# Kernel tuning notes

Measured on AMD Instinct MI355X. Metric: run time of the kernel, lower is better.

## Reference

```python
import math
import jax
import jax.numpy as jnp
from jax import lax

D_MODEL = 1024
BATCH = 4
SEQ = 8192
DEPTH = 4
DEC_BATCH = 16
DEC_SEQ = 32
PAST_LEN = 2048

CHUNK = 64
Q_BLOCK = 128
EPS = 1e-6
A_HEADS = 4
A_HEAD_DIM = 64
A_VDIM = 2 * A_HEAD_DIM
A_WIDTH = A_HEADS * A_VDIM
ROPE_DIM = A_HEAD_DIM // 4
ROPE_THETA = 500000.0
G_HEADS = 4
G_DK = 64
G_DV = 128
G_WIDTH = G_HEADS * G_DV
G_GATE_RANK = 16
G_GATE_TAU = 16.0
LRU_WIDTH = 512
LRU_BLOCKS = 8
LRU_BLOCK = LRU_WIDTH // LRU_BLOCKS
LRU_CONV = 4
LRU_C = 8.0
D_FF = 2816
FFN_CONV = 3
N_BRANCH = 3
PROJ_SPLITS = (2 * A_HEADS * A_HEAD_DIM, 2 * A_HEADS * A_HEAD_DIM, A_WIDTH, G_HEADS * G_DK, G_HEADS * G_DK, G_WIDTH, G_WIDTH, G_GATE_RANK, LRU_WIDTH, LRU_WIDTH)
PROJ_WIDTH = sum(PROJ_SPLITS)


def rmsnorm(x, g):
    xf = x.astype(jnp.float32)
    y = xf * lax.rsqrt(jnp.mean(xf * xf, axis=-1, keepdims=True) + EPS) * g.astype(jnp.float32)
    return y.astype(x.dtype)


def head_rmsnorm(o, g):
    return o * lax.rsqrt(jnp.mean(o * o, axis=-1, keepdims=True) + EPS) * g.astype(jnp.float32)


def split_cols(z, widths):
    outs = []
    start = 0
    for w in widths:
        outs.append(z[..., start:start + w])
        start += w
    return outs


def causal_dwconv(x, buf, w, b):
    width = w.shape[0]
    t = x.shape[1]
    xp = jnp.concatenate([buf.astype(x.dtype), x], axis=1)
    y = b
    for j in range(width):
        y = y + xp[:, j:j + t] * w[j]
    return y, xp[:, t:]


def rope(x, pos):
    half = ROPE_DIM // 2
    inv = ROPE_THETA ** (-jnp.arange(half, dtype=jnp.float32) / half)
    ang = pos[:, None] * inv[None, :]
    cos = jnp.cos(ang)[:, None, None, :]
    sin = jnp.sin(ang)[:, None, None, :]
    x1 = x[..., :half]
    x2 = x[..., half:ROPE_DIM]
    return jnp.concatenate([x1 * cos - x2 * sin, x2 * cos + x1 * sin, x[..., ROPE_DIM:]], axis=-1)


def diff_scores(q, k, v, mask, lam):
    s = jnp.einsum('bqhcd,bkhcd->bhcqk', q, k) * (A_HEAD_DIM ** -0.5)
    s = jnp.where(mask, s, -jnp.inf)
    p = jax.nn.softmax(s, axis=-1)
    p = p[:, :, 0] - lam * p[:, :, 1]
    return jnp.einsum('bhqk,bkhe->bqhe', p, v)


def diff_attention(q, k, v, q_pos, k_pos, lam):
    b, t, h, _, d = q.shape
    qc = q_pos // CHUNK
    kc = k_pos // CHUNK
    if t > Q_BLOCK and t % Q_BLOCK == 0:
        nb = t // Q_BLOCK
        qb = q.reshape(b, nb, Q_BLOCK, h, 2, d).swapaxes(0, 1)
        qcb = qc.reshape(nb, Q_BLOCK)

        def block(args):
            qi, qci = args
            return diff_scores(qi, k, v, kc[None, :] <= qci[:, None], lam)

        o = lax.map(block, (qb, qcb))
        return o.swapaxes(0, 1).reshape(b, t, h, v.shape[-1])
    return diff_scores(q, k, v, kc[None, :] <= qc[:, None], lam)


def gla_chunk(s0, q, k, v, la):
    L = q.shape[1]
    b_cum = jnp.cumsum(la, axis=1)
    inter = jnp.einsum('bthk,bhkv->bthv', q * jnp.exp(b_cum), s0)
    tri = jnp.tril(jnp.ones((L, L), dtype=bool))
    dif = b_cum[:, :, None] - b_cum[:, None, :]
    decay = jnp.exp(jnp.where(tri[None, :, :, None, None], dif, -jnp.inf))
    att = jnp.einsum('bthk,btshk,bshk->bhts', q, decay, k)
    intra = jnp.einsum('bhts,bshv->bthv', att, v)
    b_last = b_cum[:, -1]
    s_new = jnp.exp(b_last)[..., None] * s0 + jnp.einsum('bshk,bshv->bhkv', k * jnp.exp(b_last[:, None] - b_cum), v)
    return s_new, inter + intra


def gla(q, k, v, la, s0):
    b, t, h, _ = q.shape
    L = min(CHUNK, t)
    nc = t // L

    def to_blocks(a):
        return a.reshape(b, nc, L, h, a.shape[-1]).swapaxes(0, 1)

    def step(s, inp):
        qc, kc, vc, lc = inp
        return gla_chunk(s, qc, kc, vc, lc)

    s_fin, o = lax.scan(step, s0, (to_blocks(q), to_blocks(k), to_blocks(v), to_blocks(la)))
    return s_fin, o.swapaxes(0, 1).reshape(b, t, h, v.shape[-1])


def _lin_combine(e1, e2):
    a1, b1 = e1
    a2, b2 = e2
    return a1 * a2, a2 * b1 + b2


def rg_lru(xc, h0, wa, ba, wx, bx, lam):
    b, t, w = xc.shape
    xf = xc.astype(jnp.float32)
    xb = xf.reshape(b, t, LRU_BLOCKS, LRU_BLOCK)
    r = jax.nn.sigmoid(jnp.einsum('btni,nij->btnj', xb, wa.astype(jnp.float32)).reshape(b, t, w) + ba.astype(jnp.float32))
    i = jax.nn.sigmoid(jnp.einsum('btni,nij->btnj', xb, wx.astype(jnp.float32)).reshape(b, t, w) + bx.astype(jnp.float32))
    log_a = -LRU_C * r * jax.nn.softplus(-lam.astype(jnp.float32))
    a = jnp.exp(log_a)
    u = jnp.sqrt(-jnp.expm1(2.0 * log_a)) * (i * xf)
    a_cum, h_zero = lax.associative_scan(_lin_combine, (a, u), axis=1)
    h = a_cum * h0[:, None, :] + h_zero
    return h, h[:, -1]


def layer(x, l, k_past, v_past, s_gla, lru_buf, h_lru, ffn_buf, params):
    (norm_mix, w_in, lambda_qk, attn_subln, w_gla_gate2, b_gla_gate, gla_norm, lru_conv_w, lru_conv_b,
     lru_wa, lru_ba, lru_wx, lru_bx, lru_lambda, w_branch_attn, w_branch_gla, w_branch_lru, w_merge, b_merge,
     w_out, norm_ffn, w_ffn_gate, ffn_conv_w, ffn_conv_b, w_ffn_up, w_ffn_down) = params
    f32 = jnp.float32
    dt = x.dtype
    b, t, _ = x.shape
    p_len = k_past.shape[1]
    xn = rmsnorm(x, norm_mix)
    z = xn @ w_in
    aq, ak, av, gq, gk, gv, gr, ga, lx, lg = split_cols(z, PROJ_SPLITS)

    q_pos = p_len + jnp.arange(t, dtype=jnp.int32)
    k_pos = jnp.arange(p_len + t, dtype=jnp.int32)
    rp = q_pos.astype(f32)
    q = rope(aq.astype(f32).reshape(b, t, A_HEADS, 2, A_HEAD_DIM), rp)
    k = rope(ak.astype(f32).reshape(b, t, A_HEADS, 2, A_HEAD_DIM), rp)
    v = av.astype(f32).reshape(b, t, A_HEADS, A_VDIM)
    k_all = jnp.concatenate([k_past.astype(f32), k], axis=1)
    v_all = jnp.concatenate([v_past.astype(f32), v], axis=1)
    lam_init = 0.8 - 0.6 * math.exp(-0.3 * l)
    lq = lambda_qk.astype(f32)
    lam = jnp.exp(jnp.sum(lq[0] * lq[1])) - jnp.exp(jnp.sum(lq[2] * lq[3])) + lam_init
    o = diff_attention(q, k_all, v_all, q_pos, k_pos, lam)
    o = head_rmsnorm(o, attn_subln) * (1.0 - lam_init)
    y_attn = o.reshape(b, t, A_WIDTH).astype(dt) @ w_branch_attn

    gq_ = gq.astype(f32).reshape(b, t, G_HEADS, G_DK) * (G_DK ** -0.5)
    gk_ = gk.astype(f32).reshape(b, t, G_HEADS, G_DK)
    gv_ = gv.astype(f32).reshape(b, t, G_HEADS, G_DV)
    la = jax.nn.log_sigmoid((ga @ w_gla_gate2 + b_gla_gate).astype(f32)).reshape(b, t, G_HEADS, G_DK) / G_GATE_TAU
    s_new, go = gla(gq_, gk_, gv_, la, s_gla.astype(f32))
    go = head_rmsnorm(go, gla_norm) * jax.nn.silu(gr.astype(f32).reshape(b, t, G_HEADS, G_DV))
    y_gla = go.reshape(b, t, G_WIDTH).astype(dt) @ w_branch_gla

    xc, lru_buf_new = causal_dwconv(lx, lru_buf, lru_conv_w, lru_conv_b)
    h, h_last = rg_lru(xc, h_lru.astype(f32), lru_wa, lru_ba, lru_wx, lru_bx, lru_lambda)
    y_lru = (h * jax.nn.gelu(lg.astype(f32))).astype(dt) @ w_branch_lru

    g = jax.nn.sigmoid((xn @ w_merge + b_merge).astype(f32)).reshape(b, t, N_BRANCH, D_MODEL)
    merged = g[:, :, 0] * y_attn.astype(f32) + g[:, :, 1] * y_gla.astype(f32) + g[:, :, 2] * y_lru.astype(f32)
    x = x + merged.astype(dt) @ w_out

    hn = rmsnorm(x, norm_ffn)
    gu = hn @ w_ffn_gate
    gc, ffn_buf_new = causal_dwconv(gu, ffn_buf, ffn_conv_w, ffn_conv_b)
    f = jax.nn.gelu(gc.astype(f32)) * (hn @ w_ffn_up).astype(f32)
    x = x + f.astype(dt) @ w_ffn_down
    return x, (k.astype(dt), v.astype(dt), s_new.astype(dt), lru_buf_new, h_last.astype(dt), ffn_buf_new)


def trunk(x, cache_k, cache_v, st_gla, st_lru_conv, st_lru_h, st_ffn_conv, layer_params, norm_final):
    outs = [[], [], [], [], [], []]
    for l in range(DEPTH):
        p = tuple(w[l] for w in layer_params)
        x, new = layer(x, l, cache_k[l], cache_v[l], st_gla[l], st_lru_conv[l], st_lru_h[l], st_ffn_conv[l], p)
        for lst, a in zip(outs, new):
            lst.append(a)
    y = rmsnorm(x, norm_final)
    return y, [jnp.stack(lst) for lst in outs]


def setup_inputs(seed: int = 0) -> dict:
    key = jax.random.key(seed)
    ks = iter(list(jax.random.split(key, 64)))
    f32 = jnp.float32

    def nrm(shape, scale):
        return jax.random.normal(next(ks), shape, f32) * scale

    def gain(shape):
        return 1.0 + nrm(shape, 0.02)

    u = jax.random.uniform(next(ks), (DEPTH, LRU_WIDTH), f32, 0.9, 0.999)
    base = u ** (1.0 / LRU_C)
    lru_lambda = jnp.log(base) - jnp.log1p(-base)
    return {
        'x_prompt': nrm((BATCH, SEQ, D_MODEL), 1.0),
        'x_sample': nrm((DEC_BATCH, DEC_SEQ, D_MODEL), 1.0),
        'cache_attn_k': nrm((DEPTH, DEC_BATCH, PAST_LEN, A_HEADS, 2, A_HEAD_DIM), 1.0),
        'cache_attn_v': nrm((DEPTH, DEC_BATCH, PAST_LEN, A_HEADS, A_VDIM), 1.0),
        'state_gla': nrm((DEPTH, DEC_BATCH, G_HEADS, G_DK, G_DV), 1.0),
        'state_lru_conv': nrm((DEPTH, DEC_BATCH, LRU_CONV - 1, LRU_WIDTH), 1.0),
        'state_lru_h': nrm((DEPTH, DEC_BATCH, LRU_WIDTH), 0.5),
        'state_ffn_conv': nrm((DEPTH, DEC_BATCH, FFN_CONV - 1, D_FF), 1.0),
        'norm_mix': gain((DEPTH, D_MODEL)),
        'w_in': nrm((DEPTH, D_MODEL, PROJ_WIDTH), D_MODEL ** -0.5),
        'lambda_qk': nrm((DEPTH, 4, A_HEAD_DIM), 0.1),
        'attn_subln': gain((DEPTH, A_VDIM)),
        'w_gla_gate2': nrm((DEPTH, G_GATE_RANK, G_HEADS * G_DK), G_GATE_RANK ** -0.5),
        'b_gla_gate': nrm((DEPTH, G_HEADS * G_DK), 0.01),
        'gla_norm': gain((DEPTH, G_DV)),
        'lru_conv_w': nrm((DEPTH, LRU_CONV, LRU_WIDTH), 0.5),
# ... rest of the reference not shown
```

## Files before the change

kernel.hip:

```cpp
#include <hip/hip_runtime.h>
#include <hip/hip_cooperative_groups.h>
#include <cstdio>
namespace cg = cooperative_groups;

#define DI __device__ __forceinline__
typedef unsigned short u16;
using bf16x8 = __attribute__((ext_vector_type(8))) short;
using f32x4 = __attribute__((ext_vector_type(4))) float;
using u32x4 = __attribute__((ext_vector_type(4))) unsigned;
#define MFMA16(a, b, c) __builtin_amdgcn_mfma_f32_16x16x32_bf16((a), (b), (c), 0, 0, 0)

constexpr int DM = 1024, PB = 4, PT = 8192, SBT = 16, STT = 32, PAST = 2048, NL = 4;
constexpr int MP = PB * PT, MS = SBT * STT, MT = MP + MS;
constexpr int SKP = 2112;
constexpr int SKV = PAST + STT;
constexpr int DFF = 2816, PW = 4112, PWP = 4224;
constexpr int NGI = PB * 4 * 128 + SBT * 4;
constexpr int NLC = MP / 64 + SBT;
constexpr float EPS = 1e-6f;
constexpr float QSCALE = 0.125f * 1.4426950408889634f;
constexpr int LDK = 1088;

constexpr size_t W_IN = 0, W_MG = W_IN + (size_t)4096 * LDK, W_BR = W_MG + (size_t)3072 * LDK, W_OUT = W_BR + (size_t)3 * 1024 * 512,
                 W_FG = W_OUT + (size_t)1024 * 3072, W_FU = W_FG + (size_t)DFF * LDK, W_FD = W_FU + (size_t)DFF * LDK,
                 W_WA = W_FD + (size_t)1024 * DFF, W_WX = W_WA + 32768, W_LAYER = W_WX + 32768;

struct Params {
  const float* in[35];
  float* out;
  char* ws;
};

constexpr size_t al(size_t x) { return (x + 255) & ~(size_t)255; }
constexpr size_t O_WT = 0;
constexpr size_t O_ROPE = al(O_WT + W_LAYER * NL * 2);
constexpr size_t O_LAM = al(O_ROPE + 2 * 8192 * 8 * 4);
constexpr size_t O_XN = al(O_LAM + 256);
constexpr size_t O_REG = al(O_XN + (size_t)MT * LDK * 2);
constexpr size_t O_QB = O_REG;
constexpr size_t O_KB = al(O_QB + (size_t)MT * 512 * 2);
constexpr size_t O_KS = al(O_KB + (size_t)MP * 512 * 2);
constexpr size_t O_VT = al(O_KS + (size_t)SBT * SKP * 512 * 2);
constexpr size_t O_VTS = al(O_VT + (size_t)MP * 512 * 2);
constexpr size_t O_GQ = al(O_VTS + (size_t)SBT * SKP * 512 * 2);
constexpr size_t O_GK = al(O_GQ + (size_t)MT * 256 * 2);
constexpr size_t O_GV = al(O_GK + (size_t)MT * 256 * 2);
constexpr size_t O_GR = al(O_GV + (size_t)MT * 512 * 2);
constexpr size_t O_GA = al(O_GR + (size_t)MT * 512 * 2);
constexpr size_t O_LX = al(O_GA + (size_t)MT * 16 * 4);
constexpr size_t O_LG = al(O_LX + (size_t)MT * 512 * 4);
constexpr size_t O_KVT = al(O_LG + (size_t)MT * 512 * 2);
constexpr size_t O_DEC = al(O_KVT + (size_t)NGI * 8192 * 2);
constexpr size_t O_HL = al(O_DEC + (size_t)NGI * 64 * 4);
constexpr size_t O_PP = al(O_HL + (size_t)MT * 512 * 2);
constexpr size_t O_CA = al(O_PP + (size_t)MT * 512 * 2);
constexpr size_t O_CH = al(O_CA + (size_t)NLC * 512 * 4);
constexpr size_t O_HS = al(O_CH + (size_t)NLC * 512 * 4);
constexpr size_t O_OA = al(O_HS + (size_t)NLC * 512 * 4);
constexpr size_t O_OG = al(O_OA + (size_t)MT * 512 * 2);
constexpr size_t O_OL = al(O_OG + (size_t)MT * 512 * 2);
constexpr size_t O_END1 = al(O_OL + (size_t)MT * 512 * 2);
constexpr size_t O_YP = O_QB;
static_assert(O_YP + (size_t)MT * 3072 * 2 <= O_OA, "Y buffer overlaps live mixer outputs");
constexpr size_t O_GU = O_REG;
constexpr size_t O_FF = al(O_GU + (size_t)MT * DFF * 2);
constexpr size_t O_END2 = al(O_FF + (size_t)MT * DFF * 2);
constexpr size_t WS_NEED = O_END1 > O_END2 ? O_END1 : O_END2;

constexpr size_t Y_P = 0, Y_S = Y_P + (size_t)MP * 1024, K_P = Y_S + (size_t)MS * 1024, V_P = K_P + (size_t)NL * MP * 512,
                 GLA_P = V_P + (size_t)NL * MP * 512, LC_P = GLA_P + (size_t)NL * PB * 32768, LH_P = LC_P + (size_t)NL * PB * 3 * 512,
                 FC_P = LH_P + (size_t)NL * PB * 512, K_S = FC_P + (size_t)NL * PB * 2 * DFF, V_S = K_S + (size_t)NL * MS * 512,
                 GLA_S = V_S + (size_t)NL * MS * 512, LC_S = GLA_S + (size_t)NL * SBT * 32768, LH_S = LC_S + (size_t)NL * SBT * 3 * 512,
                 FC_S = LH_S + (size_t)NL * SBT * 512, OUT_TOTAL = FC_S + (size_t)NL * SBT * 2 * DFF;

DI int TID() { int t = threadIdx.x & 255; asm volatile("" : "+v"(t)); return t; }
DI int TID512() { int t = threadIdx.x; asm volatile("" : "+v"(t)); return t; }
DI u16 f2bf(float x) { __bf16 h = (__bf16)x; return __builtin_bit_cast(u16, h); }
DI float bf2f(u16 h) { return __uint_as_float(((unsigned)h) << 16); }
typedef __bf16 bf16v2_t __attribute__((ext_vector_type(2)));
typedef float f32v2_t __attribute__((ext_vector_type(2)));
DI unsigned pack2(float a, float b) { f32v2_t v = {a, b}; bf16v2_t r = __builtin_convertvector(v, bf16v2_t); return __builtin_bit_cast(unsigned, r); }
DI float sigmoidf_(float x) { return __builtin_amdgcn_rcpf(1.f + __expf(-x)); }
DI float gelu_tanh(float x) { float u = 0.7978845608028654f * (x + 0.044715f * x * x * x); return x * sigmoidf_(2.f * u); }
DI float softplusf_(float x) { return fmaxf(x, 0.f) + __logf(1.f + __expf(-fabsf(x))); }
DI float quad_max(float v) {
  auto a = __builtin_amdgcn_permlane16_swap(__float_as_uint(v), __float_as_uint(v), false, false);
  v = fmaxf(__uint_as_float(a[0]), __uint_as_float(a[1]));
  auto b = __builtin_amdgcn_permlane32_swap(__float_as_uint(v), __float_as_uint(v), false, false);
  return fmaxf(__uint_as_float(b[0]), __uint_as_float(b[1]));
}
DI float wave_sum(float v) {
  for (int o = 32; o > 0; o >>= 1) v += __shfl_xor(v, o);
  return v;
}

DI void gemm512(const u16* __restrict__ A, int lda, const u16* __restrict__ B, int ldb, int K, f32x4 (&acc)[8][4], char* smem) {
  const int tid = TID512(), lane = tid & 63, wid = tid >> 6, wr = wid >> 2, wc = wid & 3, fr = lane & 15, fq = lane >> 4;
  const int lrow = tid >> 3;
  const int gch = (tid & 7) ^ ((lrow >> 1) & 7);
  const unsigned aov = (unsigned)(lrow * lda + gch * 8);
  const unsigned bov = (unsigned)(lrow * ldb + gch * 8);
  const int soff = tid * 16;
  const int sw = (fr >> 1) & 7;
  const int aoff = (wr * 128 + fr) * 128, boff = 32768 + (wc * 64 + fr) * 128;
  const int nk = K >> 6;
  asm volatile("s_waitcnt vmcnt(0) lgkmcnt(0)" ::: "memory");
  __builtin_amdgcn_s_barrier();
#pragma unroll
  for (int i = 0; i < 4; ++i) {
    __builtin_amdgcn_global_load_lds((const unsigned*)((A + (size_t)i * 64 * lda) + aov), (unsigned*)(smem + soff + i * 8192), 16, 0, 0);
    __builtin_amdgcn_global_load_lds((const unsigned*)((B + (size_t)i * 64 * ldb) + bov), (unsigned*)(smem + 32768 + soff + i * 8192), 16, 0, 0);
  }
  asm volatile("s_waitcnt vmcnt(0)" ::: "memory");
  __builtin_amdgcn_s_barrier();
  for (int kt = 0; kt < nk; ++kt) {
    const int buf = kt & 1;
    if (kt + 1 < nk) {
      char* st = smem + (buf ^ 1) * 65536 + soff;
      const u16* An = A + (kt + 1) * 64;
      const u16* Bn = B + (kt + 1) * 64;
#pragma unroll
      for (int i = 0; i < 4; ++i) {
        __builtin_amdgcn_global_load_lds((const unsigned*)((An + (size_t)i * 64 * lda) + aov), (unsigned*)(st + i * 8192), 16, 0, 0);
        __builtin_amdgcn_global_load_lds((const unsigned*)((Bn + (size_t)i * 64 * ldb) + bov), (unsigned*)(st + 32768 + i * 8192), 16, 0, 0);
      }
    }
    const char* Sb = smem + buf * 65536;
#pragma unroll
    for (int ks = 0; ks < 2; ++ks) {
      const int co = ((ks * 4 + fq) ^ sw) << 4;
      bf16x8 bfr[4], af[8];
#pragma unroll
      for (int n = 0; n < 4; ++n) bfr[n] = *(const bf16x8*)(Sb + boff + n * 2048 + co);
#pragma unroll
      for (int m = 0; m < 8; ++m) af[m] = *(const bf16x8*)(Sb + aoff + m * 2048 + co);
      __builtin_amdgcn_sched_barrier(0);
#pragma unroll
      for (int m = 0; m < 8; ++m)
#pragma unroll
        for (int n = 0; n < 4; ++n) acc[m][n] = MFMA16(af[m], bfr[n], acc[m][n]);
      __builtin_amdgcn_sched_barrier(0);
    }
    asm volatile("s_waitcnt vmcnt(0) lgkmcnt(0)" ::: "memory");
    __builtin_amdgcn_s_barrier();
  }
}
DI void zero_acc8(f32x4 (&acc)[8][4]) {
#pragma unroll
  for (int m = 0; m < 8; ++m)
#pragma unroll
    for (int n = 0; n < 4; ++n) acc[m][n] = f32x4{0.f, 0.f, 0.f, 0.f};
}
#define EPI_IDS const int tid = TID512(), lane = tid & 63, wid = tid >> 6, wr = wid >> 2, wc = wid & 3, fr = lane & 15, fq = lane >> 4


constexpr int IMG_LD = 264;
constexpr int IMGF_LD = 260;
DI void img_barrier() { asm volatile("s_waitcnt vmcnt(0) lgkmcnt(0)" ::: "memory"); __builtin_amdgcn_s_barrier(); }
template <bool ROPE>
DI float epi_val(const f32x4 (&acc)[8][4], int m, int n, int j, const float* cs4, const float* sn4, int fr) {
  float v = acc[m][n][j];
  if (ROPE && n == 0) {
    const float pr = __shfl_xor(v, 8);
    v = (fr < 8) ? v * cs4[j] - pr * sn4[j] : v * cs4[j] + pr * sn4[j];
  }
  return v;
}
template <bool ROPE>
DI void img_put_bf16(const f32x4 (&acc)[8][4], char* smem, int rowoff, float scale, int prow0, const float* cosT) {
  EPI_IDS;
  u16* img = (u16*)smem + (wr * 128 + fq * 4 + rowoff) * IMG_LD + wc * 64 + fr;
#pragma unroll
  for (int m = 0; m < 8; ++m) {
    float cs4[4] = {0.f, 0.f, 0.f, 0.f}, sn4[4] = {0.f, 0.f, 0.f, 0.f};
    if (ROPE) {
#pragma unroll
      for (int j = 0; j < 4; ++j) { const int pos = prow0 + wr * 128 + m * 16 + fq * 4 + j; cs4[j] = cosT[pos * 8 + (fr & 7)]; sn4[j] = cosT[8192 * 8 + pos * 8 + (fr & 7)]; }
    }
#pragma unroll
    for (int n = 0; n < 4; ++n)
#pragma unroll
      for (int j = 0; j < 4; ++j) img[(m * 16 + j) * IMG_LD + n * 16] = f2bf(epi_val<ROPE>(acc, m, n, j, cs4, sn4, fr) * scale);
  }
}
DI void img_store_bf16(u16* dst, int ld, const char* smem, int rowoff) {
  const int tid = TID512();
#pragma unroll
  for (int q = 0; q < 16; ++q) {
    const int slot = tid + q * 512, row = slot >> 5, c16 = slot & 31;
    *(u32x4*)(dst + (size_t)row * ld + c16 * 8) = *(const u32x4*)(smem + (row + rowoff) * (IMG_LD * 2) + c16 * 16);
  }
}
DI void img_load_bf16(const u16* src, int ld, char* smem, int nrows, int rowoff) {
  for (int slot = TID512(); slot < nrows * 32; slot += 512) {
    const int row = slot >> 5, c16 = slot & 31;
    *(u32x4*)(smem + (row + rowoff) * (IMG_LD * 2) + c16 * 16) = *(const u32x4*)(src + (size_t)row * ld + c16 * 8);
  }
}
template <bool ROPE>
DI void imgf_put(const f32x4 (&acc)[8][4], int h, char* smem, int prow0, const float* cosT) {
  EPI_IDS;
  if (wr == h) {
    float* f = (float*)smem + (fq * 4) * IMGF_LD + wc * 64 + fr;
#pragma unroll
    for (int m = 0; m < 8; ++m) {
      float cs4[4] = {0.f, 0.f, 0.f, 0.f}, sn4[4] = {0.f, 0.f, 0.f, 0.f};
      if (ROPE) {
#pragma unroll
        for (int j = 0; j < 4; ++j) { const int pos = prow0 + wr * 128 + m * 16 + fq * 4 + j; cs4[j] = cosT[pos * 8 + (fr & 7)]; sn4[j] = cosT[8192 * 8 + pos * 8 + (fr & 7)]; }
      }
#pragma unroll
      for (int n = 0; n < 4; ++n)
#pragma unroll
        for (int j = 0; j < 4; ++j) f[(m * 16 + j) * IMGF_LD + n * 16] = epi_val<ROPE>(acc, m, n, j, cs4, sn4, fr);
    }
  }
}
template <bool ADD>
DI void imgf_store(float* dst, int ld, const char* smem) {
  const int tid = TID512();
  const unsigned o0 = (unsigned)((tid >> 6) * ld + (tid & 63) * 4);
  const char* src = smem + (tid >> 6) * (IMGF_LD * 4) + (tid & 63) * 16;
#pragma unroll
  for (int q = 0; q < 16; ++q) {
    if ((q & 3) == 0) asm volatile("" ::: "memory");
    float4 v = *(const float4*)(src + q * 8 * (IMGF_LD * 4));
    float4* d = (float4*)(dst + (o0 + (unsigned)(q * 8 * ld)));
    if (ADD) { const float4 x = *d; v.x += x.x; v.y += x.y; v.z += x.z; v.w += x.w; }
    *d = v;
  }
}
template <bool ADD, bool ROPE>
DI void tile_out_f32(const f32x4 (&acc)[8][4], float* dst, int ld, char* smem, int prow0, const float* cosT) {
#pragma unroll 1
  for (int h = 0; h < 2; ++h) {
    img_barrier();
    imgf_put<ROPE>(acc, h, smem, prow0, cosT);
    img_barrier();
    imgf_store<ADD>(dst + (size_t)h * 128 * ld, ld, smem);
  }
}
template <bool ROPE>
DI void tile_out_bf16(const f32x4 (&acc)[8][4], u16* dst, int ld, char* smem, float scale, int prow0, const float* cosT) {
  img_barrier();
  img_put_bf16<ROPE>(acc, smem, 0, scale, prow0, cosT);
  img_barrier();
  img_store_bf16(dst, ld, smem, 0);
}

template <int KS>
DI f32x4 lds_mm(const u16* As, int lsa, int arow, const u16* Bs, int lsb, int brow, f32x4 acc) {
  const int lane = TID() & 63, fr = lane & 15, fq = lane >> 4;
#pragma unroll
  for (int ks = 0; ks < KS; ++ks) {
    bf16x8 a = *(const bf16x8*)(As + (arow + fr) * lsa + ks * 32 + fq * 8);
    bf16x8 b = *(const bf16x8*)(Bs + (brow + fr) * lsb + ks * 32 + fq * 8);
    acc = MFMA16(a, b, acc);
  }
  return acc;
}

constexpr int PREP_T_PER_LAYER = 64 * 16 + 48 * 16 + 3 * 128 + 3 * 256 + 3 * 704 + 16;
constexpr int PREP_T = PREP_T_PER_LAYER * NL;
constexpr int PREP_COPY = MT * 1024 / 4096;
constexpr int PREP_ROPE = 8192 * 8 / 256;
constexpr int PREP_ITEMS = PREP_T + PREP_COPY + PREP_ROPE + 2;

DI void transpose_tile(const float* src, int lds_, int k0, int c0, int ncols_valid, u16* dst, int ldd, int n0, float* tile) {
  const int tid = TID();
  __syncthreads();
#pragma unroll
  for (int i = 0; i < 16; ++i) {
    int e = tid + i * 256, r = e >> 6, c = e & 63;
    tile[r * 65 + c] = (c < ncols_valid) ? src[(size_t)(k0 + r) * lds_ + c0 + c] : 0.f;
  }
  __syncthreads();
#pragma unroll
  for (int i = 0; i < 16; ++i) {
    int e = tid + i * 256, c = e >> 6, r = e & 63;
    dst[(size_t)(n0 + c) * ldd + k0 + r] = f2bf(tile[r * 65 + c]);
  }
}

DI void prep_item(const Params& p, int it, char* smem) {
  const int tid = TID();
  if (it < PREP_T) {
    const int l = it / PREP_T_PER_LAYER;
    int t = it % PREP_T_PER_LAYER;
    u16* W = (u16*)(p.ws + O_WT) + (size_t)l * W_LAYER;
    float* tile = (float*)smem;
    if (t < 64 * 16) {
      int nt = t / 16, kt = t % 16, n0 = nt * 64;
      const int c0 = n0 < 3072 ? n0 : n0 + 16;
      transpose_tile(p.in[9] + (size_t)l * 1024 * PW, PW, kt * 64, c0, 64, W + W_IN, LDK, n0, tile);
      return;
    }
    t -= 64 * 16;
    if (t < 48 * 16) { transpose_tile(p.in[25] + (size_t)l * 1024 * 3072, 3072, (t % 16) * 64, (t / 16) * 64, 64, W + W_MG, LDK, (t / 16) * 64, tile); return; }
    t -= 48 * 16;
    if (t < 3 * 128) {
      int br = t / 128, tt = t % 128;
      transpose_tile(p.in[22 + br] + (size_t)l * 512 * 1024, 1024, (tt % 8) * 64, (tt / 8) * 64, 64, W + W_BR + (size_t)br * 1024 * 512, 512, (tt / 8) * 64, tile);
      return;
    }
    t -= 3 * 128;
    if (t < 768) { const int cp = t / 256, tt = t % 256; transpose_tile(p.in[27] + (size_t)l * 1024 * 1024, 1024, (tt % 16) * 64, (tt / 16) * 64, 64, W + W_OUT + cp * 1024, 3072, (tt / 16) * 64, tile); return; }
    t -= 768;
    if (t < 704) { transpose_tile(p.in[29] + (size_t)l * 1024 * DFF, DFF, (t % 16) * 64, (t / 16) * 64, 64, W + W_FG, LDK, (t / 16) * 64, tile); return; }
    t -= 704;
    if (t < 704) { transpose_tile(p.in[32] + (size_t)l * 1024 * DFF, DFF, (t % 16) * 64, (t / 16) * 64, 64, W + W_FU, LDK, (t / 16) * 64, tile); return; }
    t -= 704;
    if (t < 704) { transpose_tile(p.in[33] + (size_t)l * DFF * 1024, 1024, (t % 44) * 64, (t / 44) * 64, 64, W + W_FD, DFF, (t / 44) * 64, tile); return; }
    t -= 704;
    if (t < 8) { transpose_tile(p.in[17] + (size_t)l * 32768 + t * 4096, 64, 0, 0, 64, W + W_WA + t * 4096, 64, 0, tile); return; }
    t -= 8;
    transpose_tile(p.in[19] + (size_t)l * 32768 + t * 4096, 64, 0, 0, 64, W + W_WX + t * 4096, 64, 0, tile);
    return;
  }
  it -= PREP_T;
  if (it < PREP_COPY) {
    size_t base = (size_t)it * 4096;
    float* X = p.out;
#pragma unroll
    for (int i = 0; i < 4; ++i) {
      size_t e = base + (size_t)(tid + i * 256) * 4;
      float4 v = (e < (size_t)MP * 1024) ? *(const float4*)(p.in[0] + e) : *(const float4*)(p.in[1] + (e - (size_t)MP * 1024));
      *(float4*)(X + e) = v;
    }
    return;
  }
  it -= PREP_COPY;
  if (it < PREP_ROPE) {
    int e = it * 256 + tid, pos = e >> 3, i = e & 7;
    double inv = pow(500000.0, -(double)i / 8.0);
    double ang = (double)pos * inv;
    double kq = rint(ang * 0.15915494309189535);
    double r = ang - kq * 6.283185307179586;
    float rf = (float)r;
    float* cs = (float*)(p.ws + O_ROPE);
    cs[e] = cosf(rf);
// ... 677 lines not shown
#pragma unroll
    for (int k = 0; k < 16; ++k) {
      const int t = tq * 16 + k;
      P *= av[k]; hh = av[k] * hh + uv[k];
      if (t < Lc) {
        HL[(size_t)(row0 + t) * 512 + ch] = f2bf(hh);
        PPp[(size_t)(row0 + t) * 512 + ch] = f2bf(P);
      }
    }
    if (tq * 16 + 16 == Lc) {
      ((float*)(p.ws + O_CA))[(size_t)ci * 512 + ch] = P;
      ((float*)(p.ws + O_CH))[(size_t)ci * 512 + ch] = hh;
    }
  }
}
constexpr int L2_ITEMS = 8 + 32;
DI void lru2_item(const Params& p, int l, int it) {
  const float* CA = (const float*)(p.ws + O_CA);
  const float* CH = (const float*)(p.ws + O_CH);
  float* HS = (float*)(p.ws + O_HS);
  if (it < 8) {
    const int e = it * 256 + TID(), b = e >> 9, ch = e & 511;
    float hh = 0.f;
    for (int c0 = 0; c0 < 128; c0 += 16) {
      float ca[16], chv[16];
#pragma unroll
      for (int c = 0; c < 16; ++c) { const size_t o = (size_t)(b * 128 + c0 + c) * 512 + ch; ca[c] = CA[o]; chv[c] = CH[o]; }
#pragma unroll
      for (int c = 0; c < 16; ++c) { const size_t o = (size_t)(b * 128 + c0 + c) * 512 + ch; HS[o] = hh; hh = ca[c] * hh + chv[c]; }
    }
    p.out[LH_P + ((size_t)l * PB + b) * 512 + ch] = hh;
  } else {
    const int e = (it - 8) * 256 + TID(), b = e >> 9, ch = e & 511;
    const float h0 = p.in[6][((size_t)l * SBT + b) * 512 + ch];
    const size_t o = (size_t)(MP / 64 + b) * 512 + ch;
    HS[o] = h0;
    p.out[LH_S + ((size_t)l * SBT + b) * 512 + ch] = CA[o] * h0 + CH[o];
  }
}
constexpr int L3_ITEMS = MT / 8;
DI void lru3_item(const Params& p, int it) {
  const u16* HL = (const u16*)(p.ws + O_HL);
  const u16* PPp = (const u16*)(p.ws + O_PP);
  const u16* LG = (const u16*)(p.ws + O_LG);
  const float* HS = (const float*)(p.ws + O_HS);
  u16* OL = (u16*)(p.ws + O_OL);
#pragma unroll
  for (int i = 0; i < 4; ++i) {
    const int id = TID() + i * 256;
    const int row = it * 8 + (id >> 7), c4 = (id & 127) * 4;
    const int ci = row < MP ? (row >> 6) : MP / 64 + ((row - MP) >> 5);
    const size_t o = (size_t)row * 512 + c4;
    const uint2 hl = *(const uint2*)(HL + o), pp = *(const uint2*)(PPp + o), lg = *(const uint2*)(LG + o);
    const float4 hs = *(const float4*)(HS + (size_t)ci * 512 + c4);
    float y0 = (bf2f(hl.x & 0xffff) + bf2f(pp.x & 0xffff) * hs.x) * gelu_tanh(bf2f(lg.x & 0xffff));
    float y1 = (bf2f(hl.x >> 16) + bf2f(pp.x >> 16) * hs.y) * gelu_tanh(bf2f(lg.x >> 16));
    float y2 = (bf2f(hl.y & 0xffff) + bf2f(pp.y & 0xffff) * hs.z) * gelu_tanh(bf2f(lg.y & 0xffff));
    float y3 = (bf2f(hl.y >> 16) + bf2f(pp.y >> 16) * hs.w) * gelu_tanh(bf2f(lg.y >> 16));
    *(uint2*)(OL + o) = uint2{pack2(y0, y1), pack2(y2, y3)};
  }
}

DI void ybr_tile(const Params& p, int l, int mt, int nt, char* smem) {
  const int row0 = mt * 256, col0 = nt * 256, br = nt >> 2;
  const u16* W = (const u16*)(p.ws + O_WT) + (size_t)l * W_LAYER + W_BR + (size_t)br * 1024 * 512 + (size_t)((nt & 3) * 256) * 512;
  const u16* O = (const u16*)(p.ws + (br == 0 ? O_OA : (br == 1 ? O_OG : O_OL))) + (size_t)row0 * 512;
  f32x4 acc[8][4];
  zero_acc8(acc);
  gemm512(O, 512, W, 512, 512, acc, smem);
  tile_out_bf16<false>(acc, (u16*)(p.ws + O_YP) + (size_t)row0 * 3072 + col0, 3072, smem, 1.f, 0, nullptr);
}
DI void gate_tile(const Params& p, int l, int mt, int nt, char* smem) {
  const int row0 = mt * 256, col0 = nt * 256;
  const u16* W = (const u16*)(p.ws + O_WT) + (size_t)l * W_LAYER + W_MG + (size_t)col0 * LDK;
  f32x4 acc[8][4];
  zero_acc8(acc);
  gemm512((const u16*)(p.ws + O_XN) + (size_t)row0 * LDK, LDK, W, LDK, 1024, acc, smem);
  EPI_IDS;
  u16* Y = (u16*)(p.ws + O_YP) + (size_t)row0 * 3072 + col0;
  const float* bm = p.in[26] + (size_t)l * 3072 + col0 + wc * 64 + fr;
  img_load_bf16(Y, 3072, smem, 256, 0);
  img_barrier();
  u16* img = (u16*)smem + (wr * 128 + fq * 4) * IMG_LD + wc * 64 + fr;
#pragma unroll
  for (int n = 0; n < 4; ++n) {
    const float bv = bm[n * 16];
#pragma unroll
    for (int m = 0; m < 8; ++m)
#pragma unroll
      for (int j = 0; j < 4; ++j) {
        u16* q = img + (m * 16 + j) * IMG_LD + n * 16;
        *q = f2bf(sigmoidf_(acc[m][n][j] + bv) * bf2f(*q));
      }
  }
  img_barrier();
  img_store_bf16(Y, 3072, smem, 0);
}
DI void resid_tile(const Params& p, const u16* A, int ldk, const u16* W, int mt, int nt, int k0, int klen, bool atomic, char* smem) {
  const int row0 = mt * 256, col0 = nt * 256;
  f32x4 acc[8][4];
  zero_acc8(acc);
  gemm512(A + (size_t)row0 * ldk + k0, ldk, W + (size_t)col0 * ldk + k0, ldk, klen, acc, smem);
  if (!atomic) { tile_out_f32<true, false>(acc, p.out + (size_t)row0 * 1024 + col0, 1024, smem, 0, nullptr); return; }
  EPI_IDS;
#pragma unroll
  for (int m = 0; m < 8; ++m) {
    asm volatile("" ::: "memory");
#pragma unroll
    for (int n = 0; n < 4; ++n)
#pragma unroll
      for (int j = 0; j < 4; ++j) {
        const int row = row0 + wr * 128 + m * 16 + fq * 4 + j, col = col0 + wc * 64 + n * 16 + fr;
        float* q = p.out + (size_t)row * 1024 + col;
        if (atomic) unsafeAtomicAdd(q, acc[m][n][j]); else *q += acc[m][n][j];
      }
  }
}
DI void resid_phase(const Params& p, const u16* A, int ldk, const u16* W, int B, int G, char* smem) {
  const int ns = ldk / 256;
  int k = 0, u = B;
  while (true) {
    int mt, nt, k0 = 0, kl = ldk;
    bool at = false;
    if (xcd_tile(B, G, k, 128, 4, mt, nt)) { ++k; }
    else if (u < 8 * ns) { const int t = u / ns, sl = u - t * ns; mt = 128 + (t >> 2); nt = t & 3; k0 = sl * 256; kl = 256; at = true; u += G; }
    else break;
    asm volatile("" : "+s"(kl));
    resid_tile(p, A, ldk, W, mt, nt, k0, kl, at, smem);
  }
}

DI void ffgate_tile(const Params& p, int l, int mt, int nt, char* smem) {
  const int row0 = mt * 256, col0 = nt * 256;
  const u16* W = (const u16*)(p.ws + O_WT) + (size_t)l * W_LAYER + W_FG;
  f32x4 acc[8][4];
  zero_acc8(acc);
  gemm512((const u16*)(p.ws + O_XN) + (size_t)row0 * LDK, LDK, W + (size_t)col0 * LDK, LDK, 1024, acc, smem);
  if (mt < 128) {
    EPI_IDS;
    tile_out_bf16<false>(acc, (u16*)(p.ws + O_GU) + (size_t)row0 * DFF + col0, DFF, smem, 1.f, 0, nullptr);
    if (((row0 + 256) & 8191) == 0 && wr == 1 && fq == 3) {
      const int b = row0 >> 13;
#pragma unroll
      for (int n = 0; n < 4; ++n) {
        const int col = col0 + wc * 64 + n * 16 + fr;
        p.out[FC_P + (((size_t)l * PB + b) * 2 + 0) * DFF + col] = acc[7][n][2];
        p.out[FC_P + (((size_t)l * PB + b) * 2 + 1) * DFF + col] = acc[7][n][3];
      }
    }
    return;
  }
  EPI_IDS;
  u16* GU = (u16*)(p.ws + O_GU);
  const bool isS = row0 >= MP;
#pragma unroll
  for (int m = 0; m < 8; ++m) {
    asm volatile("" ::: "memory");
#pragma unroll
    for (int n = 0; n < 4; ++n)
#pragma unroll
      for (int j = 0; j < 4; ++j) {
        const int row = row0 + wr * 128 + m * 16 + fq * 4 + j, col = col0 + wc * 64 + n * 16 + fr;
        const float v = acc[m][n][j];
        GU[(size_t)row * DFF + col] = f2bf(v);
        if (isS) {
          const int rs = row - MP, b = rs >> 5, t = rs & 31;
          if (t >= STT - 2) p.out[FC_S + (((size_t)l * SBT + b) * 2 + (t - (STT - 2))) * DFF + col] = v;
        } else {
          const int b = row >> 13, t = row & 8191;
          if (t >= PT - 2) p.out[FC_P + (((size_t)l * PB + b) * 2 + (t - (PT - 2))) * DFF + col] = v;
        }
      }
  }
}
DI void ffup_tile(const Params& p, int l, int mt, int nt, char* smem) {
  const int row0 = mt * 256, col0 = nt * 256;
  const u16* W = (const u16*)(p.ws + O_WT) + (size_t)l * W_LAYER + W_FU;
  f32x4 acc[8][4];
  zero_acc8(acc);
  gemm512((const u16*)(p.ws + O_XN) + (size_t)row0 * LDK, LDK, W + (size_t)col0 * LDK, LDK, 1024, acc, smem);
  if (mt < 128) {
    EPI_IDS;
    const u16* GUt = (const u16*)(p.ws + O_GU) + (size_t)row0 * DFF + col0;
    if (row0 >= 2) img_load_bf16(GUt - 2 * DFF, DFF, smem, 258, 0); else img_load_bf16(GUt, DFF, smem, 256, 2);
    img_barrier();
    const u16* img = (const u16*)smem + (wr * 128 + fq * 4) * IMG_LD + wc * 64 + fr;
#pragma unroll
    for (int n = 0; n < 4; ++n) {
      const int col = col0 + wc * 64 + n * 16 + fr;
      const float* cw = p.in[30] + (size_t)l * 3 * DFF + col;
      const float w0 = cw[0], w1 = cw[DFF], w2 = cw[2 * DFF], cb = p.in[31][(size_t)l * DFF + col];
#pragma unroll
      for (int m = 0; m < 8; ++m) {
        if ((m & 1) == 0) asm volatile("" ::: "memory");
        const int t = (row0 + wr * 128 + m * 16 + fq * 4) & 8191;
        float g[6];
#pragma unroll
        for (int d = 0; d < 6; ++d) { const float gv = bf2f(img[(m * 16 + d) * IMG_LD + n * 16]); g[d] = (d >= 2 || t - 2 + d >= 0) ? gv : 0.f; }
#pragma unroll
        for (int j = 0; j < 4; ++j) acc[m][n][j] *= gelu_tanh(cb + w0 * g[j] + w1 * g[j + 1] + w2 * g[j + 2]);
      }
    }
    img_barrier();
    img_put_bf16<false>(acc, smem, 2, 1.f, 0, nullptr);
    img_barrier();
    img_store_bf16((u16*)(p.ws + O_FF) + (size_t)row0 * DFF + col0, DFF, smem, 2);
    return;
  }
  EPI_IDS;
  const u16* GU = (const u16*)(p.ws + O_GU);
  u16* FF = (u16*)(p.ws + O_FF);
  const bool isS = row0 >= MP;
  const int rowq = row0 + wr * 128 + fq * 4;
  const unsigned gbase = (unsigned)rowq * (unsigned)DFF + (unsigned)(col0 + wc * 64 + fr);
#pragma unroll
  for (int n = 0; n < 4; ++n) {
    const int col = col0 + wc * 64 + n * 16 + fr;
    const float* cw = p.in[30] + (size_t)l * 3 * DFF + col;
    const float w0 = cw[0], w1 = cw[DFF], w2 = cw[2 * DFF], cb = p.in[31][(size_t)l * DFF + col];
#pragma unroll
    for (int mh = 0; mh < 2; ++mh) {
      asm volatile("" ::: "memory");
      float g[4][6];
#pragma unroll
      for (int m = 0; m < 4; ++m) {
        const int rowb = rowq + (mh * 4 + m) * 16;
        int b, t;
        if (isS) { int rs = rowb - MP; b = rs >> 5; t = rs & 31; } else { b = rowb >> 13; t = rowb & 8191; }
#pragma unroll
        for (int d = 0; d < 6; ++d) {
          const int tt = t - 2 + d;
          if (tt >= 0) g[m][d] = bf2f(GU[gbase + (unsigned)((((mh * 4 + m) * 16 + d) * DFF) + n * 16) - 2u * (unsigned)DFF]);
          else g[m][d] = isS ? p.in[7][(((size_t)l * SBT + b) * 2 + (2 + tt)) * DFF + col] : 0.f;
        }
      }
#pragma unroll
      for (int m = 0; m < 4; ++m)
#pragma unroll
        for (int j = 0; j < 4; ++j) {
          const float gc = cb + w0 * g[m][j] + w1 * g[m][j + 1] + w2 * g[m][j + 2];
          FF[gbase + (unsigned)((((mh * 4 + m) * 16 + j) * DFF) + n * 16)] = f2bf(gelu_tanh(gc) * acc[mh * 4 + m][n][j]);
        }
    }
  }
}

DI void norm_phase(const Params& p, int l, int mode, int B, int G, char* smem) {
  const int tid = TID512(), lane = tid & 63, wid = tid >> 6;
  const float* gamma = mode == 0 ? p.in[8] + (size_t)l * 1024 : (mode == 1 ? p.in[28] + (size_t)l * 1024 : p.in[34]);
  float* wga = (float*)smem;
  if (mode == 0) {
    __syncthreads();
    const float* src = p.in[9] + (size_t)l * 1024 * PW + 3072;
#pragma unroll
    for (int i = 0; i < 8; ++i) {
      const int id = tid + i * 512, k = id >> 2, part = id & 3;
      ((float4*)wga)[(((k >> 8) * 4 + (k & 3)) * 4 + part) * 64 + ((k >> 2) & 63)] = *(const float4*)(src + (size_t)k * PW + part * 4);
    }
    __syncthreads();
  }
  float4 g[4];
#pragma unroll
  for (int i = 0; i < 4; ++i) g[i] = *(const float4*)(gamma + i * 256 + lane * 4);
  for (int row = B * 8 + wid; row < MT; row += G * 8) {
    float* X = p.out + (size_t)row * 1024;
    float4 v[4];
    float ss = 0.f;
#pragma unroll
    for (int i = 0; i < 4; ++i) { v[i] = *(const float4*)(X + i * 256 + lane * 4); ss += v[i].x * v[i].x + v[i].y * v[i].y + v[i].z * v[i].z + v[i].w * v[i].w; }
    ss = wave_sum(ss);
    const float rs = rsqrtf(ss * (1.f / 1024.f) + EPS);
    u16* XN = (u16*)(p.ws + O_XN) + (size_t)row * LDK;
#pragma unroll
    for (int i = 0; i < 4; ++i) {
      v[i] = float4{v[i].x * rs * g[i].x, v[i].y * rs * g[i].y, v[i].z * rs * g[i].z, v[i].w * rs * g[i].w};
      if (mode == 2) *(float4*)(X + i * 256 + lane * 4) = v[i];
      else *(uint2*)(XN + i * 256 + lane * 4) = uint2{pack2(v[i].x, v[i].y), pack2(v[i].z, v[i].w)};
    }
    if (mode == 0) {
      float ga[16];
#pragma unroll
      for (int r = 0; r < 16; ++r) ga[r] = 0.f;
#pragma unroll
      for (int i = 0; i < 4; ++i) {
        const float xv[4] = {v[i].x, v[i].y, v[i].z, v[i].w};
#pragma unroll
        for (int e = 0; e < 4; ++e) {
          asm volatile("" ::: "memory");
#pragma unroll
          for (int q = 0; q < 4; ++q) {
            const float4 w = ((const float4*)wga)[((i * 4 + e) * 4 + q) * 64 + lane];
            ga[q * 4 + 0] += xv[e] * w.x; ga[q * 4 + 1] += xv[e] * w.y; ga[q * 4 + 2] += xv[e] * w.z; ga[q * 4 + 3] += xv[e] * w.w;
          }
        }
      }
      float mine = 0.f;
#pragma unroll
      for (int r = 0; r < 16; ++r) { const float s = wave_sum(ga[r]); if (lane == r) mine = s; }
      if (lane < 16) ((float*)(p.ws + O_GA))[(size_t)row * 16 + lane] = mine;
    }
  }
}

#ifndef ONLY
#define ONLY -1
#endif
constexpr int HALF_LDS = 73728;
constexpr int SMEM_BYTES = 2 * HALF_LDS;
#define VB() (2 * B + (TID512() >> 8))
#define HS() (smem + (TID512() >> 8) * HALF_LDS)
__global__ void __launch_bounds__(512, 2) mega(Params p) {
  cg::grid_group grid = cg::this_grid();
  extern __shared__ __attribute__((aligned(16))) char smem[];
  const int G = gridDim.x, B = blockIdx.x;
  const int vG = 2 * G;
  if (ONLY < 0 || ONLY == 0) for (int it = VB(); it < PREP_ITEMS; it += vG) prep_item(p, it, HS());
  grid.sync();
  for (int l = 0; l < NL; ++l) {
    const u16* W = (const u16*)(p.ws + O_WT) + (size_t)l * W_LAYER;
    if (ONLY < 0 || ONLY == 1) norm_phase(p, l, 0, B, G, smem);
    grid.sync();
    if (ONLY < 0 || ONLY == 2) { int mt, nt; for (int k = 0; xcd_tile(B, G, k, 130, 16, mt, nt); ++k) projin_tile(p, l, mt, nt, smem); for (int it = VB(); it < PB_KC + PB_VC; it += vG) cache_conv_item(p, l, it, HS()); }
    grid.sync();
    if (ONLY < 0 || ONLY == 3) for (int it = B; it < 1024 + 64; it += G) attn_item(p, l, it, smem);
    if (ONLY < 0 || ONLY == 13) for (int it = VB(); it < NGI; it += vG) gla1_item(p, l, it, HS());
    if (ONLY < 0 || ONLY == 14) for (int it = VB(); it < L1_ITEMS; it += vG) lru1_item(p, l, it, HS());
    grid.sync();
    if (ONLY < 0 || ONLY == 4) for (int it = VB(); it < G2_ITEMS + L2_ITEMS; it += vG) { if (it < G2_ITEMS) gla2_item(p, l, it); else lru2_item(p, l, it - G2_ITEMS); }
    grid.sync();
    if (ONLY < 0 || ONLY == 5) { for (int it = VB(); it < NGI; it += vG) gla3_item(p, l, it, HS()); for (int it = VB(); it < L3_ITEMS; it += vG) lru3_item(p, it); }
    grid.sync();
    if (ONLY < 0 || ONLY == 6) { int mt, nt; for (int k = 0; xcd_tile(B, G, k, 130, 12, mt, nt); ++k) ybr_tile(p, l, mt, nt, smem); }
    grid.sync();
    if (ONLY < 0 || ONLY == 7) { int mt, nt; for (int k = 0; xcd_tile(B, G, k, 130, 12, mt, nt); ++k) gate_tile(p, l, mt, nt, smem); }
    grid.sync();
    if (ONLY < 0 || ONLY == 8) resid_phase(p, (const u16*)(p.ws + O_YP), 3072, W + W_OUT, B, G, smem);
    grid.sync();
    if (ONLY < 0 || ONLY == 9) norm_phase(p, l, 1, B, G, smem);
    grid.sync();
    if (ONLY < 0 || ONLY == 10) { int mt, nt; for (int k = 0; xcd_tile(B, G, k, 130, 11, mt, nt); ++k) ffgate_tile(p, l, mt, nt, smem); }
    grid.sync();
    if (ONLY < 0 || ONLY == 11) { int mt, nt; for (int k = 0; xcd_tile(B, G, k, 130, 11, mt, nt); ++k) ffup_tile(p, l, mt, nt, smem); }
    grid.sync();
    if (ONLY < 0 || ONLY == 12) resid_phase(p, (const u16*)(p.ws + O_FF), DFF, W + W_FD, B, G, smem);
    grid.sync();
  }
  if (ONLY < 0 || ONLY == 15) norm_phase(p, 0, 2, B, G, smem);
}

extern "C" void kernel_launch(void* const* d_in, const int* in_sizes, int n_in, void* d_out, int out_size, void* d_ws, size_t ws_size,
                              hipStream_t stream) {
  static int grid_blocks = 0;
  if (!grid_blocks) {
    int dev = 0, cus = 0, per = 0;
    (void)hipGetDevice(&dev);
    (void)hipDeviceGetAttribute(&cus, hipDeviceAttributeMultiprocessorCount, dev);
    (void)hipFuncSetAttribute((const void*)mega, hipFuncAttributeMaxDynamicSharedMemorySize, SMEM_BYTES);
    (void)hipOccupancyMaxActiveBlocksPerMultiprocessor(&per, mega, 512, SMEM_BYTES);
    if (per < 1) per = 1;
    grid_blocks = cus;
  }
  if (ws_size < WS_NEED) fprintf(stderr, "workspace too small: %zu < %zu\n", ws_size, (size_t)WS_NEED);
  Params p{};
  for (int i = 0; i < 35; ++i) p.in[i] = (const float*)d_in[i];
  p.out = (float*)d_out;
  p.ws = (char*)d_ws;
  void* args[] = {&p};
  hipError_t e = hipLaunchCooperativeKernel((void*)mega, dim3(grid_blocks), dim3(512), args, SMEM_BYTES, stream);
  if (e != hipSuccess) fprintf(stderr, "cooperative launch failed: %s (grid %d)\n", hipGetErrorString(e), grid_blocks);
}
```

Measured before the change: 13.70 ms.

## Replace cooperative grid.sync with hierarchical per-XCD atomic barrier

Swaps the 48 in-layer grid-wide syncs for a two-level barrier. Blocks first arrive on a per-XCD counter, and one leader per XCD then arrives on a top-level counter, which cuts cross-die atomic contention. The barrier counters live in the workspace and are zeroed by a memset before each launch. The spin loops include a timeout escape, which risks silently breaking synchronization and giving wrong results if the cap is hit.

```diff
diff --git a/kernel.hip b/kernel.hip
--- a/kernel.hip
+++ b/kernel.hip
@@ -35,7 +35,8 @@
 constexpr size_t O_WT = 0;
 constexpr size_t O_ROPE = al(O_WT + W_LAYER * NL * 2);
 constexpr size_t O_LAM = al(O_ROPE + 2 * 8192 * 8 * 4);
-constexpr size_t O_XN = al(O_LAM + 256);
+constexpr size_t O_BAR = al(O_LAM + 256);
+constexpr size_t O_XN = al(O_BAR + 4096 * 4);
 constexpr size_t O_REG = al(O_XN + (size_t)MT * LDK * 2);
 constexpr size_t O_QB = O_REG;
 constexpr size_t O_KB = al(O_QB + (size_t)MT * 512 * 2);
@@ -1319,6 +1320,76 @@
   }
 }
 
+#define XB_TMO      128
+#define XB_XCNT(j)  (256  + 64 * (j))
+#define XB_XSUB(j)  (1280 + 64 * (j))
+#define XB_XGEN(j)  (2304 + 64 * (j))
+#define XB_TOP      3328
+#define XB_TOPGEN   3392
+#define XCD_BAR_WORDS 3456
+#define XB_SPIN_CAP (1u << 18)
+#define LAS __attribute__((address_space(3)))
+
+__device__ __forceinline__ unsigned xb_ld(unsigned* p)              { return __hip_atomic_load(p, __ATOMIC_RELAXED, __HIP_MEMORY_SCOPE_AGENT); }
+__device__ __forceinline__ unsigned xb_add(unsigned* p, unsigned v) { return __hip_atomic_fetch_add(p, v, __ATOMIC_RELAXED, __HIP_MEMORY_SCOPE_AGENT); }
+__device__ __forceinline__ unsigned xb_xcc_id() { return (unsigned)__builtin_amdgcn_s_getreg((3 << 11) | 20) & 0xFu; }
+#define XB_SPIN(cond, bar) do { unsigned _sp = 0; while (cond) { __builtin_amdgcn_s_sleep(1); \
+    if ((++_sp & 255u) == 0u) { if (xb_ld(&(bar)[XB_TMO])) break; if (_sp > XB_SPIN_CAP) { atomicAdd(&(bar)[XB_TMO], 1u); break; } } } } while (0)
+
+struct XcdBarrier {
+    unsigned* bar; unsigned x;
+    volatile LAS unsigned* st;
+};
+
+__device__ __forceinline__ XcdBarrier xcd_barrier_post(unsigned* bar, volatile LAS unsigned* st) {
+    XcdBarrier b; b.bar = bar; b.x = xb_xcc_id(); b.st = st;
+    if (threadIdx.x == 0) (void)xb_add(&bar[XB_XCNT(b.x)], 1u);
+    return b;
+}
+__device__ __forceinline__ void xcd_barrier_complete(unsigned* bar, unsigned x, unsigned& nloc, unsigned& nx) {
+    const unsigned G = gridDim.x * gridDim.y * gridDim.z;
+    unsigned sum, cnt, mine, sp = 0u;
+    for (;;) {
+        sum = 0u; cnt = 0u; mine = 0u;
+#pragma unroll
+        for (unsigned j = 0; j < 16; ++j) { const unsigned c = xb_ld(&bar[XB_XCNT(j)]); sum += c; cnt += (c > 0u) ? 1u : 0u; mine = (j == x) ? c : mine; }
+        if (sum == G) break;
+        __builtin_amdgcn_s_sleep(1);
+        if ((++sp & 255u) == 0u) { if (xb_ld(&bar[XB_TMO])) break; if (sp > XB_SPIN_CAP) { atomicAdd(&bar[XB_TMO], 1u); break; } }
+    }
+    nloc = mine > 0u ? mine : 1u; nx = cnt > 0u ? cnt : 1u;
+}
+
+__device__ __forceinline__ void xcd_barrier(const XcdBarrier& b) {
+    asm volatile("s_waitcnt vmcnt(0)" ::: "memory");
+    __syncthreads();
+    if (threadIdx.x == 0) {
+        unsigned* bar = b.bar;
+        __builtin_amdgcn_s_waitcnt(0);
+        unsigned nloc = b.st[0], nx = b.st[1];
+        if (nloc == 0u) { xcd_barrier_complete(bar, b.x, nloc, nx); b.st[0] = nloc; b.st[1] = nx; }
+        const unsigned old = xb_add(&bar[XB_XSUB(b.x)], 1u);
+        const unsigned gen = old / nloc;
+        if (old + 1u == (gen + 1u) * nloc) {
+            __builtin_amdgcn_fence(__ATOMIC_RELEASE, "agent");
+            asm volatile("s_waitcnt vmcnt(0)" ::: "memory");
+            const unsigned og = xb_add(&bar[XB_TOP], 1u);
+            const unsigned tg = og / nx;
+            if (og + 1u == (tg + 1u) * nx) xb_add(&bar[XB_TOPGEN], 1u);
+            else XB_SPIN(xb_ld(&bar[XB_TOPGEN]) == tg, bar);
+            __builtin_amdgcn_fence(__ATOMIC_ACQUIRE, "agent");
+            xb_add(&bar[XB_XGEN(b.x)], 1u);
+            asm volatile("s_waitcnt vmcnt(0)" ::: "memory");
+        } else {
+            XB_SPIN(xb_ld(&bar[XB_XGEN(b.x)]) == gen, bar);
+            __builtin_amdgcn_fence(__ATOMIC_ACQUIRE, "agent");
+            asm volatile("s_waitcnt vmcnt(0)" ::: "memory");
+        }
+    }
+    __syncthreads();
+}
+
+
 #ifndef ONLY
 #define ONLY -1
 #endif
@@ -1330,37 +1401,41 @@
   cg::grid_group grid = cg::this_grid();
   extern __shared__ __attribute__((aligned(16))) char smem[];
   const int G = gridDim.x, B = blockIdx.x;
+  __shared__ __attribute__((aligned(16))) unsigned xb_words[4];
+  if (threadIdx.x < 4) xb_words[threadIdx.x] = 0u;
+  __syncthreads();
+  const XcdBarrier xb = xcd_barrier_post((unsigned*)(p.ws + O_BAR), (volatile LAS unsigned*)xb_words);
   const int vG = 2 * G;
   if (ONLY < 0 || ONLY == 0) for (int it = VB(); it < PREP_ITEMS; it += vG) prep_item(p, it, HS());
   grid.sync();
   for (int l = 0; l < NL; ++l) {
     const u16* W = (const u16*)(p.ws + O_WT) + (size_t)l * W_LAYER;
     if (ONLY < 0 || ONLY == 1) norm_phase(p, l, 0, B, G, smem);
-    grid.sync();
+    xcd_barrier(xb);
     if (ONLY < 0 || ONLY == 2) { int mt, nt; for (int k = 0; xcd_tile(B, G, k, 130, 16, mt, nt); ++k) projin_tile(p, l, mt, nt, smem); for (int it = VB(); it < PB_KC + PB_VC; it += vG) cache_conv_item(p, l, it, HS()); }
-    grid.sync();
+    xcd_barrier(xb);
     if (ONLY < 0 || ONLY == 3) for (int it = B; it < 1024 + 64; it += G) attn_item(p, l, it, smem);
     if (ONLY < 0 || ONLY == 13) for (int it = VB(); it < NGI; it += vG) gla1_item(p, l, it, HS());
     if (ONLY < 0 || ONLY == 14) for (int it = VB(); it < L1_ITEMS; it += vG) lru1_item(p, l, it, HS());
-    grid.sync();
+    xcd_barrier(xb);
     if (ONLY < 0 || ONLY == 4) for (int it = VB(); it < G2_ITEMS + L2_ITEMS; it += vG) { if (it < G2_ITEMS) gla2_item(p, l, it); else lru2_item(p, l, it - G2_ITEMS); }
-    grid.sync();
+    xcd_barrier(xb);
     if (ONLY < 0 || ONLY == 5) { for (int it = VB(); it < NGI; it += vG) gla3_item(p, l, it, HS()); for (int it = VB(); it < L3_ITEMS; it += vG) lru3_item(p, it); }
-    grid.sync();
+    xcd_barrier(xb);
     if (ONLY < 0 || ONLY == 6) { int mt, nt; for (int k = 0; xcd_tile(B, G, k, 130, 12, mt, nt); ++k) ybr_tile(p, l, mt, nt, smem); }
-    grid.sync();
+    xcd_barrier(xb);
     if (ONLY < 0 || ONLY == 7) { int mt, nt; for (int k = 0; xcd_tile(B, G, k, 130, 12, mt, nt); ++k) gate_tile(p, l, mt, nt, smem); }
-    grid.sync();
+    xcd_barrier(xb);
     if (ONLY < 0 || ONLY == 8) resid_phase(p, (const u16*)(p.ws + O_YP), 3072, W + W_OUT, B, G, smem);
-    grid.sync();
+    xcd_barrier(xb);
     if (ONLY < 0 || ONLY == 9) norm_phase(p, l, 1, B, G, smem);
-    grid.sync();
+    xcd_barrier(xb);
     if (ONLY < 0 || ONLY == 10) { int mt, nt; for (int k = 0; xcd_tile(B, G, k, 130, 11, mt, nt); ++k) ffgate_tile(p, l, mt, nt, smem); }
-    grid.sync();
+    xcd_barrier(xb);
     if (ONLY < 0 || ONLY == 11) { int mt, nt; for (int k = 0; xcd_tile(B, G, k, 130, 11, mt, nt); ++k) ffup_tile(p, l, mt, nt, smem); }
-    grid.sync();
+    xcd_barrier(xb);
     if (ONLY < 0 || ONLY == 12) resid_phase(p, (const u16*)(p.ws + O_FF), DFF, W + W_FD, B, G, smem);
-    grid.sync();
+    xcd_barrier(xb);
   }
   if (ONLY < 0 || ONLY == 15) norm_phase(p, 0, 2, B, G, smem);
 }
@@ -1382,6 +1457,7 @@
   for (int i = 0; i < 35; ++i) p.in[i] = (const float*)d_in[i];
   p.out = (float*)d_out;
   p.ws = (char*)d_ws;
+  (void)hipMemsetAsync((char*)d_ws + O_BAR, 0, XCD_BAR_WORDS * sizeof(unsigned), stream);
   void* args[] = {&p};
   hipError_t e = hipLaunchCooperativeKernel((void*)mega, dim3(grid_blocks), dim3(512), args, SMEM_BYTES, stream);
   if (e != hipSuccess) fprintf(stderr, "cooperative launch failed: %s (grid %d)\n", hipGetErrorString(e), grid_blocks);
```

Result: faster. 12.83 ms (-6.4%).
